# Kernel tuning notes

Measured on AMD Instinct MI355X. Metric: run time of the kernel, lower is better.

Reference implementation:

```python
import math
import jax, jax.numpy as jnp
from jax import lax

D_MODEL = 2048
BATCH = 1
SEQ = 16384
DEPTH = 4
DEC_BATCH = 8
DEC_SEQ = 64
PAST_LEN = 2048

CHUNK = 64
N_MIXERS = 3
ROPE_THETA = 10000.0
EPS = 1e-6

A_HD = 64
A_VD = 2 * A_HD
A_HEADS = D_MODEL // A_VD
A_W = A_HEADS * A_VD
Q_BLOCK = 128

R_DK = 256
R_HEADS = D_MODEL // R_DK
R_DV = 2 * R_DK
R_QK = R_HEADS * R_DK
R_V = R_HEADS * R_DV

M_CHUNK = 128
M_GROUPS = 8
M_W = 2 * D_MODEL
M_GD = M_W // M_GROUPS

N_A = (DEPTH + 2) // 3
N_B = (DEPTH + 1) // 3
N_C = DEPTH // 3


def rms_norm(x, w):
    xf = x.astype(jnp.float32)
    y = xf * lax.rsqrt(jnp.mean(xf * xf, axis=-1, keepdims=True) + EPS)
    return (y * w.astype(jnp.float32)).astype(x.dtype)


def rms_norm_plain(x):
    xf = x.astype(jnp.float32)
    return xf * lax.rsqrt(jnp.mean(xf * xf, axis=-1, keepdims=True) + EPS)


def split_heads(x, heads):
    return x.reshape(x.shape[:-1] + (heads, x.shape[-1] // heads))


def rope(x, pos):
    d = x.shape[-1]
    inv = ROPE_THETA ** (-jnp.arange(0, d, 2, dtype=jnp.float32) / d)
    ang = pos.astype(jnp.float32)[:, None] * inv[None, :]
    cos = jnp.cos(ang)[None, :, None, :]
    sin = jnp.sin(ang)[None, :, None, :]
    xf = x.astype(jnp.float32)
    x1, x2 = xf[..., : d // 2], xf[..., d // 2:]
    return jnp.concatenate([x1 * cos - x2 * sin, x2 * cos + x1 * sin], axis=-1).astype(x.dtype)


def diff_lambda(lq1, lk1, lq2, lk2, lam_init):
    f = lambda a: a.astype(jnp.float32)
    return jnp.exp(jnp.sum(f(lq1) * f(lk1))) - jnp.exp(jnp.sum(f(lq2) * f(lk2))) + lam_init


def diff_project(h, pos, w_in, q_gain, k_gain):
    z = h @ w_in
    q, k, v, g = jnp.split(z, 4, axis=-1)
    q = rope(rms_norm(split_heads(q, 2 * A_HEADS), q_gain), pos)
    k = rope(rms_norm(split_heads(k, 2 * A_HEADS), k_gain), pos)
    v = split_heads(v, A_HEADS)
    return q, k, v, g


def diff_attend(q, k, v, q_pos, k_pos, lam):
    b, t = q.shape[:2]
    s_len = k.shape[1]
    sc = jnp.einsum('bthd,bshd->bhts', q.astype(jnp.float32), k.astype(jnp.float32)) * (A_HD ** -0.5)
    visible = k_pos[None, :] < ((q_pos // CHUNK + 1) * CHUNK)[:, None]
    sc = jnp.where(visible[None, None], sc, -jnp.inf)
    p = jax.nn.softmax(sc, axis=-1).reshape(b, A_HEADS, 2, t, s_len)
    a = p[:, :, 0] - lam * p[:, :, 1]
    return jnp.einsum('bhts,bshe->bthe', a, v.astype(jnp.float32))


def diff_output(o, g, sub_gain, lam_init, w_out):
    o = rms_norm(o, sub_gain) * (1.0 - lam_init)
    o = o.reshape(o.shape[:2] + (A_W,)).astype(g.dtype) * jax.nn.silu(g)
    return o @ w_out


def diff_attn_prompt(h, pos, w_in, w_out, q_gain, k_gain, lam, lam_init, sub_gain):
    q, k, v, g = diff_project(h, pos, w_in, q_gain, k_gain)
    b, s = h.shape[:2]
    nb = s // Q_BLOCK
    qb = jnp.moveaxis(q.reshape(b, nb, Q_BLOCK, 2 * A_HEADS, A_HD), 1, 0)
    pb = pos.reshape(nb, Q_BLOCK)
    o = lax.map(lambda blk: diff_attend(blk[0], k, v, blk[1], pos, lam), (qb, pb))
    o = jnp.moveaxis(o, 0, 1).reshape(b, s, A_HEADS, A_VD)
    return diff_output(o, g, sub_gain, lam_init, w_out), k, v


def diff_attn_sample(h, pos, k_past, v_past, w_in, w_out, q_gain, k_gain, lam, lam_init, sub_gain):
    q, k, v, g = diff_project(h, pos, w_in, q_gain, k_gain)
    k_all = jnp.concatenate([k_past.astype(k.dtype), k], axis=1)
    v_all = jnp.concatenate([v_past.astype(v.dtype), v], axis=1)
    k_pos = jnp.arange(k_all.shape[1], dtype=jnp.int32)
    o = diff_attend(q, k_all, v_all, pos, k_pos, lam)
    return diff_output(o, g, sub_gain, lam_init, w_out), k, v


def ret_log_gamma():
    return jnp.log1p(-(2.0 ** (-5.0 - jnp.arange(R_HEADS, dtype=jnp.float32))))


def ret_project(h, pos, w_in):
    z = h @ w_in
    q, k, v, g = jnp.split(z, [R_QK, 2 * R_QK, 2 * R_QK + R_V], axis=-1)
    q = rope(split_heads(q, R_HEADS), pos)
    k = rope(split_heads(k, R_HEADS), pos) * (R_DK ** -0.5)
    v = split_heads(v, R_HEADS)
    return q, k, v, g


def retention_chunk(state, q, k, v):
    L = q.shape[1]
    lg = ret_log_gamma()
    idx = jnp.arange(L, dtype=jnp.float32)
    diff = idx[:, None] - idx[None, :]
    decay = jnp.where(diff >= 0, jnp.exp(lg[:, None, None] * jnp.maximum(diff, 0.0)), 0.0)
    qf, kf, vf = q.astype(jnp.float32), k.astype(jnp.float32), v.astype(jnp.float32)
    inner = jnp.einsum('bihd,bjhd->bhij', qf, kf) * decay[None]
    o = jnp.einsum('bhij,bjhe->bihe', inner, vf)
    cross_decay = jnp.exp(lg[None, :] * (idx[:, None] + 1.0))
    o = o + jnp.einsum('bihd,bhde->bihe', qf, state) * cross_decay[None, :, :, None]
    k_decay = jnp.exp(lg[:, None] * (L - 1.0 - idx[None, :]))
    new_state = state * jnp.exp(lg * L)[None, :, None, None] + jnp.einsum('bjhd,bjhe,hj->bhde', kf, vf, k_decay)
    return new_state, o


def ret_output(o, g, w_out):
    o = rms_norm_plain(o)
    o = o.reshape(o.shape[:2] + (R_V,)).astype(g.dtype) * jax.nn.silu(g)
    return o @ w_out


def retention_prompt(h, pos, w_in, w_out):
    q, k, v, g = ret_project(h, pos, w_in)
    b, s = h.shape[:2]
    nc = s // CHUNK
    to_chunks = lambda a: jnp.moveaxis(a.reshape((b, nc, CHUNK) + a.shape[2:]), 1, 0)
    s0 = jnp.zeros((b, R_HEADS, R_DK, R_DV), jnp.float32)
    s_fin, o = lax.scan(lambda st, xs: retention_chunk(st, xs[0], xs[1], xs[2]), s0,
                        (to_chunks(q), to_chunks(k), to_chunks(v)))
    o = jnp.moveaxis(o, 0, 1).reshape(b, s, R_HEADS, R_DV)
    return ret_output(o, g, w_out), s_fin


def retention_sample(h, pos, state, w_in, w_out):
    q, k, v, g = ret_project(h, pos, w_in)
    s_new, o = retention_chunk(state.astype(jnp.float32), q, k, v)
    return ret_output(o, g, w_out), s_new


def cmlp_branch(h, w_in, w_out, v_gain, w_s, b_s, chunk_len):
    z = h @ w_in
    u, v, g = jnp.split(z, 3, axis=-1)
    v = rms_norm(jax.nn.gelu(v), v_gain)
    b, s = h.shape[:2]
    nc = s // chunk_len
    vc = v.reshape(b, nc, chunk_len, M_GROUPS, M_GD)
    w = jnp.tril(w_s[:, :chunk_len, :chunk_len])
    mix = jnp.einsum('gij,bcjgd->bcigd', w, vc) + b_s[:, :chunk_len].T[None, None, :, :, None]
    y = jax.nn.gelu(u) * mix.reshape(b, s, M_W).astype(u.dtype) * jax.nn.silu(g)
    return y @ w_out, v


def setup_inputs(seed: int = 0) -> dict:
    key = jax.random.key(seed)
    ks = jax.random.split(key, 24)
    nrm = lambda k, shape, scale: jax.random.normal(k, shape, jnp.float32) * scale
    gain = lambda k, shape: 1.0 + 0.01 * jax.random.normal(k, shape, jnp.float32)
    return {
        "x_prompt": nrm(ks[0], (BATCH, SEQ, D_MODEL), 1.0),
        "x_sample": nrm(ks[1], (DEC_BATCH, DEC_SEQ, D_MODEL), 1.0),
        "cache_k_attn": nrm(ks[2], (N_A, DEC_BATCH, PAST_LEN, 2 * A_HEADS, A_HD), 1.0),
        "cache_v_attn": nrm(ks[3], (N_A, DEC_BATCH, PAST_LEN, A_HEADS, A_VD), 1.0),
        "state_ret": nrm(ks[4], (N_B, DEC_BATCH, R_HEADS, R_DK, R_DV), 0.1),
        "norm_w": gain(ks[5], (DEPTH, D_MODEL)),
        "a_w_in": nrm(ks[6], (N_A, D_MODEL, 4 * A_W), D_MODEL ** -0.5),
        "a_w_out": nrm(ks[7], (N_A, A_W, D_MODEL), A_W ** -0.5),
        "a_q_gain": gain(ks[8], (N_A, A_HD)),
        "a_k_gain": gain(ks[9], (N_A, A_HD)),
        "a_lam_q1": nrm(ks[10], (N_A, A_HD), 0.1),
        "a_lam_k1": nrm(ks[11], (N_A, A_HD), 0.1),
        "a_lam_q2": nrm(ks[12], (N_A, A_HD), 0.1),
        "a_lam_k2": nrm(ks[13], (N_A, A_HD), 0.1),
        "a_sub_gain": gain(ks[14], (N_A, A_VD)),
        "r_w_in": nrm(ks[15], (N_B, D_MODEL, 2 * R_QK + 2 * R_V), D_MODEL ** -0.5),
        "r_w_out": nrm(ks[16], (N_B, R_V, D_MODEL), R_V ** -0.5),
        "c_w_in": nrm(ks[17], (N_C, D_MODEL, 3 * M_W), D_MODEL ** -0.5),
        "c_w_out": nrm(ks[18], (N_C, M_W, D_MODEL), M_W ** -0.5),
        "c_v_gain": gain(ks[19], (N_C, M_W)),
        "c_w_s": nrm(ks[20], (N_C, M_GROUPS, M_CHUNK, M_CHUNK), M_CHUNK ** -0.5),
        "c_b_s": 1.0 + nrm(ks[21], (N_C, M_GROUPS, M_CHUNK), 0.1),
    }


def reference(x_prompt, x_sample, cache_k_attn, cache_v_attn, state_ret, norm_w,
              a_w_in, a_w_out, a_q_gain, a_k_gain, a_lam_q1, a_lam_k1, a_lam_q2, a_lam_k2, a_sub_gain,
              r_w_in, r_w_out, c_w_in, c_w_out, c_v_gain, c_w_s, c_b_s):
    hp, hs = x_prompt, x_sample
    s_len = x_prompt.shape[1]
    dec_len = x_sample.shape[1]
    past = cache_k_attn.shape[2]
    pos_p = jnp.arange(s_len, dtype=jnp.int32)
    pos_s = past + jnp.arange(dec_len, dtype=jnp.int32)

    kp_l, vp_l, ks_l, vs_l = [], [], [], []
    sp_l, ss_l, vm_l = [], [], []
    for i in range(DEPTH):
        kind = i % N_MIXERS
        j = i // N_MIXERS
        np_in = rms_norm(hp, norm_w[i])
        ns_in = rms_norm(hs, norm_w[i])
        if kind == 0:
            lam_init = 0.8 - 0.6 * math.exp(-0.3 * i)
            lam = diff_lambda(a_lam_q1[j], a_lam_k1[j], a_lam_q2[j], a_lam_k2[j], lam_init)
            yp, kp, vp = diff_attn_prompt(np_in, pos_p, a_w_in[j], a_w_out[j], a_q_gain[j], a_k_gain[j],
                                          lam, lam_init, a_sub_gain[j])
            ys, kn, vn = diff_attn_sample(ns_in, pos_s, cache_k_attn[j], cache_v_attn[j], a_w_in[j], a_w_out[j],
                                          a_q_gain[j], a_k_gain[j], lam, lam_init, a_sub_gain[j])
            kp_l.append(kp); vp_l.append(vp); ks_l.append(kn); vs_l.append(vn)
        elif kind == 1:
            yp, st_p = retention_prompt(np_in, pos_p, r_w_in[j], r_w_out[j])
            ys, st_s = retention_sample(ns_in, pos_s, state_ret[j], r_w_in[j], r_w_out[j])
            sp_l.append(st_p); ss_l.append(st_s)
        else:
            yp, _ = cmlp_branch(np_in, c_w_in[j], c_w_out[j], c_v_gain[j], c_w_s[j], c_b_s[j], M_CHUNK)
            ys, v_s = cmlp_branch(ns_in, c_w_in[j], c_w_out[j], c_v_gain[j], c_w_s[j], c_b_s[j], dec_len)
            vm_l.append(v_s)
        hp = hp + yp.astype(hp.dtype)
        hs = hs + ys.astype(hs.dtype)

    return (hp, hs, jnp.stack(kp_l), jnp.stack(vp_l), jnp.stack(ks_l), jnp.stack(vs_l),
            jnp.stack(sp_l), jnp.stack(ss_l), jnp.stack(vm_l))
```

## Files before the change

kernel.hip:

```cpp
#include <hip/hip_runtime.h>
#include <cstdio>
#include <cstdint>

__device__ __forceinline__ int lane_now() { int l; asm volatile("v_mbcnt_lo_u32_b32 %0, -1, 0\n\tv_mbcnt_hi_u32_b32 %0, -1, %0" : "=v"(l)); return l; }
namespace pg8 {
#define PG8_LAS __attribute__((address_space(3)))
typedef unsigned short bf16_t;
typedef short bf16x8 __attribute__((ext_vector_type(8)));
typedef float f32x4 __attribute__((ext_vector_type(4)));
typedef unsigned u32x4 __attribute__((ext_vector_type(4)));
constexpr int BM = 256, BK = 64, HALF = 128, HTB = HALF * BK * 2, STAGE_BYTES = 8 * HTB, NXCD = 8, WGM = 8;

__host__ __device__ __forceinline__ int lds_byte(int r, int c) { const int st = (r >> 4) * 2 + (c >> 5), rr = r & 15, cc = c & 31, ob = rr * 64 + cc * 2; return st * 1024 + (ob ^ (((ob >> 9) & 1) << 5)); }
__host__ __device__ __forceinline__ void stage_rc(int b, int& R, int& C) { const int st = b / 1024, sb = b % 1024, swz = sb ^ (((sb >> 9) & 1) << 5); R = (st >> 1) * 16 + swz / 64; C = (st & 1) * 32 + (swz % 64) / 2; }
__host__ __device__ __forceinline__ int perm32(int rho) { const int n = rho >> 4, i = rho & 15; return 8 * (i >> 2) + 4 * n + (i & 3); }

struct Unit { int pm, pn; const char* a; const char* b; };
struct GemmP { int lda, ldb, nt; };

struct StaticOrder {
    int nM, nN, nwg, G, c; const char* A; const char* B; size_t ta, tb;
    __host__ __device__ void init(int nM_, int nN_, int G_, int c_, const void* A_, const void* B_, int lda, int ldb) { nM = nM_; nN = nN_; nwg = nM * nN; G = G_; c = c_; A = (const char*)A_; B = (const char*)B_; ta = (size_t)BM * lda * 2; tb = (size_t)BM * ldb * 2; }
    __host__ __device__ bool next(int i, Unit& u) const {
        const long L = (long)i * G + c; if (L >= nwg) return false;
// ... 349 lines not shown
}
__device__ __forceinline__ int tw_chunks(int K, int N) { return (K / 64) * (N / 32) / 64; }
__device__ __forceinline__ void tw_run(Frame& F, const float* W, int K, int N, bf16* WT, int c, const float* ksc = nullptr) {
    LAS float* scr = (LAS float*)(F.lds + RING_OFF + F.wave * 16384);
#pragma unroll 1
    for (int i = 0; i < 8; ++i) p0_transpose_item(W, K, N, WT, scr, c * 64 + F.wave * 8 + i, F.lane, ksc);
}
constexpr int CC_CHUNKS = 2 * (NB * PAST * DM / 4) / 8192;
__device__ __forceinline__ void cc_run(Frame& F, const float* ck, const float* cv, bf16* KC, bf16* VC, int c) {
    const size_t nvec = (size_t)NB * PAST * DM / 4;
#pragma unroll 4
    for (int k = 0; k < 16; ++k) { const size_t i = (size_t)c * 8192 + k * NTHR + F.tid;
        const bool isv = i >= nvec; const size_t e = (isv ? i - nvec : i) * 4; const size_t brow = e / DM, col = e % DM, b = brow / PAST, t = brow % PAST;
        const f32x4 x = *(const GAS f32x4*)((isv ? cv : ck) + e); v2u o; o.x = pk2(x.x, x.y); o.y = pk2(x.z, x.w);
        *(GAS v2u*)((isv ? VC : KC) + ((b * KCROWS + t) * DM + col)) = o; }
}
constexpr int TR_CHUNKS = MP * 128 / 8192;
__device__ __forceinline__ void tr_run(Frame& F, float* tab, int c) {
#pragma unroll 1
    for (int k = 0; k < 16; ++k) { const size_t e = (size_t)c * 8192 + k * NTHR + F.tid; float cs, sn; rope_cs((int)(e >> 7), (int)(e & 127), 128, cs, sn); tab[2 * e] = cs; tab[2 * e + 1] = sn; }
}
__device__ __forceinline__ int row_pos(int row) { return row < MP ? row : PAST + ((row - MP) & 63); }

struct EpiAIn {
    static constexpr int BMODE = 2;
    pg8::bf16_t *Qs, *KP, *VP, *KC, *VC, *GA; float *okp, *ovp, *oks, *ovs; const float* tab; const float* qg; const float* kg; const float* ssq;
    __device__ __forceinline__ void operator()(const pg8::f32x4 (&acc)[2][2][4][2], const pg8::Unit& u, int wr, int wc, int fr, int fq) const {
        { const int l_ = lane_now(); fr = l_ & 15; fq = l_ >> 4; }
        const int pn = u.pn, pm = u.pm, typ = pn >> 3, cl = ((pn & 7) * 4 + wc) * 64 + 8 * fq; float rs[2][4]; row_rstd(ssq, pm, wr, fr, fq, rs);
        float g1[8], g2[8];
        if (typ < 2) { const float* gp = (typ == 0 ? qg : kg) + 8 * fq; const pg8::f32x4 a = *(const pg8::f32x4*)gp, b = *(const pg8::f32x4*)(gp + 4), c = *(const pg8::f32x4*)(gp + 32), d = *(const pg8::f32x4*)(gp + 36);
#pragma unroll
            for (int e = 0; e < 4; ++e) { g1[e] = a[e]; g1[4 + e] = b[e]; g2[e] = c[e]; g2[4 + e] = d[e]; } }
#pragma unroll
        for (int ai = 0; ai < 2; ++ai)
#pragma unroll
          for (int mp = 0; mp < 2; ++mp) {
            pg8::f32x4 tq[4][4];
            if (typ < 2) {
#pragma unroll
                for (int m = 2 * mp; m < 2 * mp + 2; ++m) { const int i_ = ai * 128 + wr * 64 + m * 16 + fr; const int pos_ = pm < 64 ? pm * 256 + i_ : PAST + (i_ & 63); const float* tp_ = tab + ((size_t)pos_ * 32 + 8 * fq) * 2;
#pragma unroll
                    for (int q4 = 0; q4 < 4; ++q4) tq[m][q4] = *(const pg8::f32x4*)(tp_ + 4 * q4); } }
#pragma unroll
            for (int m = 2 * mp; m < 2 * mp + 2; ++m) {
                const int i = ai * 128 + wr * 64 + m * 16 + fr; const size_t row = (size_t)pm * 256 + i;
                float x1[8], x2[8];
#pragma unroll
                for (int e = 0; e < 4; ++e) { x1[e] = acc[ai][0][m][0][e] * rs[ai][m]; x1[4 + e] = acc[ai][0][m][1][e] * rs[ai][m]; x2[e] = acc[ai][1][m][0][e] * rs[ai][m]; x2[4 + e] = acc[ai][1][m][1][e] * rs[ai][m]; }
                size_t drow; pg8::bf16_t* dk; pg8::bf16_t* dv; float* fk; float* fv;
                if (pm < 64) { drow = row; dk = KP; dv = VP; fk = okp + row * DM; fv = ovp + row * DM; }
                else { const int s_ = (int)(row - MP); drow = (size_t)(s_ >> 6) * KCROWS + PAST + (s_ & 63); dk = KC; dv = VC; fk = oks + (size_t)s_ * DM; fv = ovs + (size_t)s_ * DM; }
                if (typ < 2) {
                    float ss = 0.f;
#pragma unroll
                    for (int k = 0; k < 8; ++k) ss += x1[k] * x1[k] + x2[k] * x2[k];
                    ss += __shfl_xor(ss, 16); ss += __shfl_xor(ss, 32);
                    const float rstd = 1.f / sqrtf(ss * (1.f / 64.f) + EPS);
                    float o1[8], o2[8];
#pragma unroll
                    for (int q4 = 0; q4 < 4; ++q4) { const pg8::f32x4 t = tq[m][q4];
#pragma unroll
                        for (int z = 0; z < 2; ++z) { const int k = 2 * q4 + z; const float c = t[2 * z], s = t[2 * z + 1], y1 = x1[k] * rstd * g1[k], y2 = x2[k] * rstd * g2[k]; o1[k] = y1 * c - y2 * s; o2[k] = y2 * c + y1 * s; } }
                    if (typ == 0) { v4u w1, w2;
                        w1.x = pk2(o1[0] * C2, o1[1] * C2); w1.y = pk2(o1[2] * C2, o1[3] * C2); w1.z = pk2(o1[4] * C2, o1[5] * C2); w1.w = pk2(o1[6] * C2, o1[7] * C2);
                        w2.x = pk2(o2[0] * C2, o2[1] * C2); w2.y = pk2(o2[2] * C2, o2[3] * C2); w2.z = pk2(o2[4] * C2, o2[5] * C2); w2.w = pk2(o2[6] * C2, o2[7] * C2);
                        *(v4u*)(Qs + row * DM + cl) = w1; *(v4u*)(Qs + row * DM + cl + 32) = w2;
                    } else { v4u w1, w2;
                        w1.x = pk2(o1[0], o1[1]); w1.y = pk2(o1[2], o1[3]); w1.z = pk2(o1[4], o1[5]); w1.w = pk2(o1[6], o1[7]);
                        w2.x = pk2(o2[0], o2[1]); w2.y = pk2(o2[2], o2[3]); w2.z = pk2(o2[4], o2[5]); w2.w = pk2(o2[6], o2[7]);
                        *(v4u*)(dk + drow * DM + cl) = w1; *(v4u*)(dk + drow * DM + cl + 32) = w2;
                        *(pg8::f32x4*)(fk + cl) = (pg8::f32x4){o1[0], o1[1], o1[2], o1[3]}; *(pg8::f32x4*)(fk + cl + 4) = (pg8::f32x4){o1[4], o1[5], o1[6], o1[7]};
                        *(pg8::f32x4*)(fk + cl + 32) = (pg8::f32x4){o2[0], o2[1], o2[2], o2[3]}; *(pg8::f32x4*)(fk + cl + 36) = (pg8::f32x4){o2[4], o2[5], o2[6], o2[7]}; }
                } else { v4u w1, w2;
                    w1.x = pk2(x1[0], x1[1]); w1.y = pk2(x1[2], x1[3]); w1.z = pk2(x1[4], x1[5]); w1.w = pk2(x1[6], x1[7]);
                    w2.x = pk2(x2[0], x2[1]); w2.y = pk2(x2[2], x2[3]); w2.z = pk2(x2[4], x2[5]); w2.w = pk2(x2[6], x2[7]);
                    if (typ == 2) { *(v4u*)(dv + drow * DM + cl) = w1; *(v4u*)(dv + drow * DM + cl + 32) = w2;
                        *(pg8::f32x4*)(fv + cl) = (pg8::f32x4){x1[0], x1[1], x1[2], x1[3]}; *(pg8::f32x4*)(fv + cl + 4) = (pg8::f32x4){x1[4], x1[5], x1[6], x1[7]};
                        *(pg8::f32x4*)(fv + cl + 32) = (pg8::f32x4){x2[0], x2[1], x2[2], x2[3]}; *(pg8::f32x4*)(fv + cl + 36) = (pg8::f32x4){x2[4], x2[5], x2[6], x2[7]}; }
                    else { *(v4u*)(GA + row * DM + cl) = w1; *(v4u*)(GA + row * DM + cl + 32) = w2; }
                }
                if (m & 1) asm volatile("" ::: "memory");
            }
        }
    }
};
__device__ __forceinline__ void attn_table(Frame& F, float* tab) {
    const size_t gt = (size_t)F.bid * NTHR + F.tid, NG = (size_t)F.G * NTHR;
    for (size_t e = gt; e < (size_t)MP * 32; e += NG) { float c, s; rope_cs((int)(e >> 5), (int)(e & 31), 32, c, s); tab[2 * e] = c; tab[2 * e + 1] = s; }
}
namespace dattn {
typedef short bf16x8 __attribute__((ext_vector_type(8)));
typedef short s16x4 __attribute__((ext_vector_type(4)));
typedef short v4i16_t __attribute__((ext_vector_type(4)));
typedef float f32x16 __attribute__((ext_vector_type(16)));
typedef unsigned u32x4 __attribute__((ext_vector_type(4)));
typedef __attribute__((address_space(3))) const char* lds_cptr;
constexpr int RINGB = 98304, WSF_OFF = RINGB, XCHB = 18432, STP = 144;
__device__ __forceinline__ int crow(int r, int hi) { return (r & 3) + 8 * (r >> 2) + 4 * hi; }
__device__ __forceinline__ void glds16(const void* gsrc, unsigned lds_dst) { unsigned keep;
    asm volatile("s_mov_b32 %0, m0\n\ts_mov_b32 m0, %2\n\ts_nop 0\n\tglobal_load_lds_dwordx4 %1, off\n\ts_mov_b32 m0, %0" : "=&s"(keep) : "v"(gsrc), "s"(lds_dst) : "memory"); }
typedef float f32x2_t __attribute__((ext_vector_type(2))); typedef __bf16 bf16x2_t __attribute__((ext_vector_type(2)));
__device__ __forceinline__ unsigned cvtpk_s(float lo, float hi) { f32x2_t v = {lo, hi}; bf16x2_t b = __builtin_convertvector(v, bf16x2_t); return __builtin_bit_cast(unsigned, b); }
#define DA_WAIT_BAR(N) asm volatile("s_waitcnt vmcnt(" #N ") lgkmcnt(0)\n\ts_barrier" ::: "memory")
__device__ __forceinline__ s16x4 vtr(lds_cptr p) { return __builtin_bit_cast(s16x4, __builtin_amdgcn_ds_read_tr16_b64_v4i16((__attribute__((address_space(3))) v4i16_t*)p)); }
struct Unit { const bf16* Q; const bf16* K; const bf16* V; const bf16* G; bf16* AO; int NT; int full; int dma0; };

constexpr int KSLOT = 16384, VSLOT = 16384, VRING = 3 * KSLOT;
#define DA_SBAR() __builtin_amdgcn_sched_barrier(0)
#define DA_PIN(x) asm volatile("" : "+v"(x))
#define DA_MFMA(a, b, c) __builtin_amdgcn_mfma_f32_32x32x16_bf16(a, b, c, 0, 0, 0)
struct DmaJob { const bf16* kp; const bf16* vp; unsigned kd0, kd1, vd0, vd1; };
__device__ __forceinline__ void dma_piece(const DmaJob& j, int i) { if (i == 0) glds16(j.kp, j.kd0); else if (i == 1) glds16(j.kp + 64, j.kd1); else if (i == 2) glds16(j.vp, j.vd0); else glds16(j.vp + 64, j.vd1); }
template <bool QK, bool PV, int VAR>
__device__ __forceinline__ void step(lds_cptr kpn, lds_cptr vp, const bf16x8 (&qr)[4], bf16x8 (&kf)[8], f32x16 (&o)[4], u32x4 (&pw)[4], float& l_reg, const DmaJob& dj) {
    f32x16 C0 = f32x16{}, C1 = f32x16{};
    s16x4 vlo[4], vhi[4];
    if constexpr (!QK) { dma_piece(dj, 0); dma_piece(dj, 1); dma_piece(dj, 2); dma_piece(dj, 3); }
#define DA_FOFF(f) ((((f) & 3) * 4096) + (((f) >> 2) * 1024))
#pragma unroll
    for (int a = 0; a < 8; ++a) {
        if constexpr (PV) { if (a >= 4) { if (VAR != 4) { vlo[a - 4] = vtr(vp + DA_FOFF(a - 4)); vhi[a - 4] = vtr(vp + DA_FOFF(a - 4) + 512); } else { vlo[a - 4] = s16x4{1, 2, 3, 4}; vhi[a - 4] = s16x4{5, 6, 7, 8}; } DA_SBAR(); } }
        if constexpr (QK) {
            if (a & 1) C1 = (a < 2) ? DA_MFMA(kf[a], qr[a >> 1], f32x16{}) : DA_MFMA(kf[a], qr[a >> 1], C1);
            else       C0 = (a < 2) ? DA_MFMA(kf[a], qr[a >> 1], f32x16{}) : DA_MFMA(kf[a], qr[a >> 1], C0);
            if (a < 4) dma_piece(dj, a);
            DA_SBAR();
        }
    }
    u32x4 pwn[4]; pwn[0] = u32x4{}; pwn[1] = u32x4{}; pwn[2] = u32x4{}; pwn[3] = u32x4{};
    float s0 = 0.f, s1 = 0.f;
#pragma unroll
    for (int p = 0; p < 16; ++p) {
        if constexpr (PV) {
            const bf16x8 vf = (bf16x8){vlo[p & 3][0], vlo[p & 3][1], vlo[p & 3][2], vlo[p & 3][3], vhi[p & 3][0], vhi[p & 3][1], vhi[p & 3][2], vhi[p & 3][3]};
            if (VAR != 3) o[p & 3] = DA_MFMA(__builtin_bit_cast(bf16x8, pw[p >> 2]), vf, o[p & 3]); else { o[p & 3][0] += __builtin_bit_cast(float, (int)vf[0] | ((int)vf[4] << 16)); }
            if (p < 12 && VAR != 4) { vlo[p & 3] = vtr(vp + DA_FOFF(p + 4)); vhi[p & 3] = vtr(vp + DA_FOFF(p + 4) + 512); }
        }
        if constexpr (QK) {
            float e0, e1;
            if (VAR == 2) { if (p < 8) { e0 = C0[2 * p]; e1 = C0[2 * p + 1]; } else { e0 = C1[2 * p - 16]; e1 = C1[2 * p - 15]; } }
            else if (p < 8) { e0 = __builtin_amdgcn_exp2f(C0[2 * p]); e1 = __builtin_amdgcn_exp2f(C0[2 * p + 1]); }
            else       { e0 = __builtin_amdgcn_exp2f(C1[2 * p - 16]); e1 = __builtin_amdgcn_exp2f(C1[2 * p - 15]); }
            s0 += e0; s1 += e1; pwn[p >> 2][p & 3] = cvtpk_s(e0, e1);
            DA_PIN(s0); DA_PIN(s1); DA_PIN(pwn[p >> 2]);
            if (p >= 8 && VAR != 6) { const int j = p - 8; kf[j] = *(const __attribute__((address_space(3))) bf16x8*)(kpn + (j >> 1) * 2048 + (j & 1) * 512); }
        }
        DA_SBAR();
    }
    if constexpr (QK) { l_reg += s0 + s1; pw[0] = pwn[0]; pw[1] = pwn[1]; pw[2] = pwn[2]; pw[3] = pwn[3]; }
#undef DA_FOFF
}

template <int VAR>
__device__ __forceinline__ void attn_unit(const Unit& u, char* shm, float lam, float one_m_li, const float* sub_gain, int tid) {
    asm volatile("" : "+v"(tid));
    const int lane = tid & 63, r32 = lane & 31, hi = lane >> 5; const int wid = __builtin_amdgcn_readfirstlane(tid >> 6), s = wid >> 2, g = wid & 3;
    const int NT = u.NT; const int wt = u.full ? (g < 2 ? NT - 1 : NT) : (g < 2 ? NT : 0);
    const unsigned lds0 = (unsigned)(uintptr_t)shm;
    float* wsf = (float*)(shm + WSF_OFF) + wid * 64;
    const bf16* ksrc = u.K + (long)lane * DM + wid * 8;
    const bf16* vsrc = u.V + (long)(16 * (wid & 3) + (lane >> 2)) * DM + (wid >> 2) * 32 + (lane & 3) * 8;
    const unsigned kdst = lds0 + wid * 1024, vdst = lds0 + VRING + wid * 1024;
#define DA_DMA_K(t, slot) do { const int tt_ = u.dma0 ? 0 : (t) < NT ? (t) : NT - 1; const bf16* kp_ = ksrc + (long)tt_ * 64 * DM; \
        glds16(kp_, (unsigned)__builtin_amdgcn_readfirstlane(kdst + (slot) * KSLOT)); glds16(kp_ + 64, (unsigned)__builtin_amdgcn_readfirstlane(kdst + 8192 + (slot) * KSLOT)); } while (0)
#define DA_DMA_V(t, slot) do { const int tt_ = u.dma0 ? 0 : (t) < NT ? (t) : NT - 1; const bf16* vp_ = vsrc + (long)tt_ * 64 * DM; \
        glds16(vp_, (unsigned)__builtin_amdgcn_readfirstlane(vdst + (slot) * VSLOT)); glds16(vp_ + 64, (unsigned)__builtin_amdgcn_readfirstlane(vdst + 8192 + (slot) * VSLOT)); } while (0)
    const lds_cptr shm3 = (lds_cptr)shm;
    const lds_cptr kp0 = shm3 + s * 8192 + hi * 1024 + r32 * 16;
    const lds_cptr vp0 = shm3 + VRING + ((lane >> 4) & 1) * 32 + (lane & 3) * 8 + (4 * hi + ((lane & 15) >> 2)) * 64;
    DA_DMA_K(0, 0); DA_DMA_K(1, 1); DA_DMA_K(2, 2); DA_DMA_V(0, 0);
    bf16x8 qr[4];
    { const bf16* Qw = u.Q + (long)(32 * g + r32) * DM + s * 64;
#pragma unroll
      for (int d0 = 0; d0 < 4; ++d0) qr[d0] = (wt > 0) ? *reinterpret_cast<const bf16x8*>(Qw + d0 * 16 + hi * 8) : (bf16x8){0, 0, 0, 0, 0, 0, 0, 0}; }
    asm volatile("" : "+v"(qr[0]), "+v"(qr[1]), "+v"(qr[2]), "+v"(qr[3]));
    f32x16 o[4]; o[0] = f32x16{}; o[1] = f32x16{}; o[2] = f32x16{}; o[3] = f32x16{};
    float l_reg = 0.f;
    u32x4 pw[4]; pw[0] = u32x4{}; pw[1] = u32x4{}; pw[2] = u32x4{}; pw[3] = u32x4{};
    DA_WAIT_BAR(0);
    bf16x8 kf[8];
#pragma unroll
    for (int j = 0; j < 8; ++j) kf[j] = *(const __attribute__((address_space(3))) bf16x8*)(kp0 + (j >> 1) * 2048 + (j & 1) * 512);
    int ks_cur = 0  , vs_prev = 2  ;
#define DA_TOP(t) \
        DA_WAIT_BAR(4);                                          \
        const int ks_next = (ks_cur == 2) ? 0 : ks_cur + 1, vs_cur = (vs_prev == 2) ? 0 : vs_prev + 1, vs_next = (vs_cur == 2) ? 0 : vs_cur + 1; \
        DmaJob dj; { const int tk_ = ((t) + 3) < NT ? ((t) + 3) : NT - 1, tv_ = ((t) + 1) < NT ? ((t) + 1) : NT - 1; dj.kp = ksrc + (long)tk_ * 64 * DM; dj.vp = vsrc + (long)tv_ * 64 * DM; \
          dj.kd0 = (unsigned)__builtin_amdgcn_readfirstlane(kdst + ks_cur * KSLOT); dj.kd1 = dj.kd0 + 8192u; dj.vd0 = (unsigned)__builtin_amdgcn_readfirstlane(vdst + vs_next * VSLOT); dj.vd1 = dj.vd0 + 8192u; }     \
        const lds_cptr kpn = kp0 + ks_next * KSLOT; const lds_cptr vp = vp0 + vs_prev * VSLOT; (void)kpn; (void)vp
#define DA_ROT() do { ks_cur = ks_next; vs_prev = vs_cur; } while (0)
    int t = 0;
    { DA_TOP(0); if (wt > 0) step<true, false, VAR>(kpn, vp, qr, kf, o, pw, l_reg, dj); else { dma_piece(dj, 0); dma_piece(dj, 1); dma_piece(dj, 2); dma_piece(dj, 3); } DA_ROT(); t = 1; }
    for (; t < wt; ++t) { DA_TOP(t); step<true, true, VAR>(kpn, vp, qr, kf, o, pw, l_reg, dj); DA_ROT(); }
    if (wt > 0) { DA_TOP(t); step<false, true, VAR>(kpn, vp, qr, kf, o, pw, l_reg, dj); DA_ROT(); ++t; }
    for (; t <= NT; ++t) { DA_TOP(t); dma_piece(dj, 0); dma_piece(dj, 1); dma_piece(dj, 2); dma_piece(dj, 3); DA_ROT(); }
#undef DA_TOP
#undef DA_ROT
    { auto rr = __builtin_amdgcn_permlane32_swap(__float_as_uint(l_reg), __float_as_uint(l_reg), false, false); l_reg = __uint_as_float(rr[0]) + __uint_as_float(rr[1]); }
    if (hi == 0) wsf[r32] = l_reg;
    DA_WAIT_BAR(0);
    float rli[16];
#pragma unroll
    for (int r = 0; r < 16; ++r) { const float lq = wsf[crow(r, hi)]; rli[r] = (s == 0 ? 1.f : -lam) / lq; }
    int le = lane; asm volatile("" : "+v"(le));
    const int r32e = le & 31, hie = le >> 5;
    float* xch = (float*)(shm + g * XCHB);
    if (s == 1 && wt > 0) {
#pragma unroll
        for (int db = 0; db < 4; ++db)
#pragma unroll
            for (int r = 0; r < 16; ++r) xch[(db * 16 + r) * 64 + le] = o[db][r] * rli[r];
    }
    DA_WAIT_BAR(0);
    if (s == 0 && wt > 0) {
#pragma unroll
        for (int db = 0; db < 4; ++db)
#pragma unroll
            for (int r = 0; r < 16; ++r) o[db][r] = o[db][r] * rli[r] + xch[(db * 16 + r) * 64 + le];
        asm volatile("s_waitcnt lgkmcnt(0)" ::: "memory");
#pragma unroll
        for (int db = 0; db < 4; ++db)
#pragma unroll
            for (int r = 0; r < 16; ++r) xch[crow(r, hie) * STP + 32 * db + r32e] = o[db][r];
        asm volatile("s_waitcnt lgkmcnt(0)" ::: "memory");
        const int row = le >> 1, half = le & 1;
        float v[64]; float ss = 0.f;
#pragma unroll
        for (int k = 0; k < 16; ++k) { const f32x4 x = *(const f32x4*)(xch + row * STP + half * 64 + 4 * k); v[4 * k] = x.x; v[4 * k + 1] = x.y; v[4 * k + 2] = x.z; v[4 * k + 3] = x.w; ss += (x.x * x.x + x.y * x.y) + (x.z * x.z + x.w * x.w); }
        ss += __shfl_xor(ss, 1);
        const float sc = one_m_li / sqrtf(ss * (1.f / 128.f) + EPS);
        const bf16* gp = u.G + (long)(32 * g + row) * DM + half * 64; bf16* op = u.AO + (long)(32 * g + row) * DM + half * 64; const float* sg = sub_gain + half * 64;
#pragma unroll
        for (int k = 0; k < 8; ++k) { const v4u g4 = *(const v4u*)(gp + 8 * k); const f32x4 ga = *(const f32x4*)(sg + 8 * k), gb = *(const f32x4*)(sg + 8 * k + 4);
            const float gg[8] = {bflo(g4.x), bfhi(g4.x), bflo(g4.y), bfhi(g4.y), bflo(g4.z), bfhi(g4.z), bflo(g4.w), bfhi(g4.w)};
            const float gn[8] = {ga.x, ga.y, ga.z, ga.w, gb.x, gb.y, gb.z, gb.w}; float y[8];
#pragma unroll
            for (int e = 0; e < 8; ++e) y[e] = v[8 * k + e] * sc * gn[e] * silu_f(gg[e]);
            v4u w; w.x = pk2(y[0], y[1]); w.y = pk2(y[2], y[3]); w.z = pk2(y[4], y[5]); w.w = pk2(y[6], y[7]);
            *(v4u*)(op + 8 * k) = w; }
    }
    DA_WAIT_BAR(0);
#undef DA_DMA_K
#undef DA_DMA_V
}
}
template <int VAR = 0>
__device__ __forceinline__ void attn_fast(Frame& F, const bf16* Qs, const bf16* KP, const bf16* VP, const bf16* KC, const bf16* VC, const bf16* GA  , bf16* AO,
                                          float lam, float one_m_li, const float* sub_gain, int dma0 = 0) {
    const int NU = 2048 + 16 * NB;
    const bool xcd = (F.G == 256);
    for (int i = 0;; ++i) {
        int qb, h, b = -1;
        if (xcd) { const int x = F.bid & 7, r = F.bid >> 3;
            if (i < 8) { h = x + 8 * (i >> 2); const int rr = (i == 0) ? (r ^ 8) : r; qb = 127 - ((i & 3) * 32 + ((i & 1) ? 31 - rr : rr)); }
            else if (i == 8 && (r & 8) == 0) { const int sb = (r & 7) + ((r >> 4) << 3); h = x + 8 * (sb >> 3); b = sb & 7; qb = 0; }
            else break;
        } else { const int idx = i * F.G + ((i & 1) ? F.G - 1 - F.bid : F.bid); if (idx >= NU) break;
            if (idx < 2048) { qb = 127 - (idx >> 4); h = idx & 15; } else { const int j = idx - 2048; b = j >> 4; h = j & 15; qb = 0; } }
        dattn::Unit u; u.dma0 = dma0;
        if (b < 0) { const long row0 = 128L * qb;
            u.Q = Qs + row0 * DM + h * 128; u.K = KP + h * 128; u.V = VP + h * 128; u.G = GA + row0 * DM + h * 128; u.AO = AO + row0 * DM + h * 128; u.NT = 2 * qb + 2; u.full = 1; }
        else { const long row0 = MP + 64L * b;
            u.Q = Qs + row0 * DM + h * 128; u.K = KC + (long)b * KCROWS * DM + h * 128; u.V = VC + (long)b * KCROWS * DM + h * 128; u.G = GA + row0 * DM + h * 128; u.AO = AO + row0 * DM + h * 128; u.NT = KCROWS / 64; u.full = 0; }
        dattn::attn_unit<VAR>(u, (char*)F.lds + RING_OFF, lam, one_m_li, sub_gain, F.tid);
    }
}
constexpr int RBLK = 72;
__device__ __forceinline__ float ret_lg2(int h) { return log2f(1.f - exp2f(-5.f - (float)h)); }
struct EpiRet {
    static constexpr int BMODE = 0;
    pg8::bf16_t* QP; pg8::bf16_t* KN; pg8::bf16_t* KT; pg8::bf16_t* VS; pg8::bf16_t* RG; const float* tab; const float* ssq;
    __device__ __forceinline__ void operator()(const pg8::f32x4 (&acc)[2][2][4][2], const pg8::Unit& u, int wr, int wc, int fr, int fq) const {
        { const int l_ = lane_now(); fr = l_ & 15; fq = l_ >> 4; }
        const int pn = u.pn, pm = u.pm; float rs[2][4]; row_rstd(ssq, pm, wr, fr, fq, rs);
#pragma unroll
        for (int ai = 0; ai < 2; ++ai)
#pragma unroll
            for (int m = 0; m < 4; ++m) {
                const int i = ai * 128 + wr * 64 + m * 16 + fr; const size_t row = (size_t)pm * 256 + i;
                const int J = pm < 64 ? pm : 64 + 4 * (pm - 64) + (i >> 6), jj = pm < 64 ? i : (i & 63), pos = pm < 64 ? (int)row : PAST + (i & 63);
                if (pn < 16) {
                    const int h = pn & 7; const bool isk = pn >= 8; const float sc = isk ? 0.0625f : 1.f;
#pragma unroll
                    for (int n = 0; n < 2; ++n) { const int c1 = wc * 32 + n * 16 + 4 * fq;
                        const pg8::f32x4 t0 = *(const pg8::f32x4*)(tab + ((size_t)pos * 128 + c1) * 2), t1 = *(const pg8::f32x4*)(tab + ((size_t)pos * 128 + c1) * 2 + 4);
                        const pg8::f32x4 x1 = acc[ai][0][m][n] * rs[ai][m], x2 = acc[ai][1][m][n] * rs[ai][m];
                        const float cs[4] = {t0[0], t0[2], t1[0], t1[2]}, sn[4] = {t0[1], t0[3], t1[1], t1[3]}; float o1[4], o2[4];
#pragma unroll
                        for (int e = 0; e < 4; ++e) { o1[e] = (x1[e] * cs[e] - x2[e] * sn[e]) * sc; o2[e] = (x2[e] * cs[e] + x1[e] * sn[e]) * sc; }
                        v2u w1, w2; w1.x = pk2(o1[0], o1[1]); w1.y = pk2(o1[2], o1[3]); w2.x = pk2(o2[0], o2[1]); w2.y = pk2(o2[2], o2[3]);
                        if (!isk) { pg8::bf16_t* p = QP + row * 4096 + h * 512 + 256 + c1; *(v2u*)p = w1; *(v2u*)(p + 128) = w2; }
                        else { pg8::bf16_t* p = KN + row * 2048 + h * 256 + c1; *(v2u*)p = w1; *(v2u*)(p + 128) = w2;
                            pg8::bf16_t* t = KT + ((size_t)(J * 8 + h) * 256 + c1) * 256 + jj;
#pragma unroll
                            for (int e = 0; e < 4; ++e) { t[(size_t)e * 256] = (pg8::bf16_t)f2bf(o1[e]); t[(size_t)(128 + e) * 256] = (pg8::bf16_t)f2bf(o2[e]); } } }
                } else if (pn < 32) {
                    const int h = (pn - 16) >> 1, half = (pn - 16) & 1; const float f = exp2f(-(float)(1 + jj) * ret_lg2(h)) * rs[ai][m];
#pragma unroll
                    for (int bj = 0; bj < 2; ++bj)
#pragma unroll
                        for (int n = 0; n < 2; ++n) { const int dv = half * 256 + bj * 128 + wc * 32 + n * 16 + 4 * fq; pg8::bf16_t* t = VS + ((size_t)(J * 8 + h) * 512 + dv) * 512 + jj;
#pragma unroll
                            for (int e = 0; e < 4; ++e) t[(size_t)e * 512] = (pg8::bf16_t)f2bf(acc[ai][bj][m][n][e] * f); }
                } else {
#pragma unroll
                    for (int bj = 0; bj < 2; ++bj)
#pragma unroll
                        for (int n = 0; n < 2; ++n) { const int c = (pn - 32) * 256 + bj * 128 + wc * 32 + n * 16 + 4 * fq; const pg8::f32x4 x = acc[ai][bj][m][n] * rs[ai][m];
                            v2u w; w.x = pk2(x[0], x[1]); w.y = pk2(x[2], x[3]); *(v2u*)(RG + row * 4096 + c) = w; }
                }
            }
    }
};
__device__ __forceinline__ size_t ret_row0(int J) { return J < 64 ? (size_t)256 * J : (size_t)MP + 64 * (J - 64); }
struct RetQKOrder {
    int G, c; const char* QP; const char* KN;
    __device__ __forceinline__ bool next(int i, pg8::Unit& u) const { const int L = i * G + c; if (L >= RBLK * 8) return false; const int J = L >> 3, h = L & 7; const size_t r0 = ret_row0(J);
        u.pm = J; u.pn = h; u.a = QP + (r0 * 4096 + h * 512 + 256) * 2; u.b = KN + (r0 * 2048 + h * 256) * 2; return true; }
    __device__ __forceinline__ void a_ready(const pg8::Unit&) const {}
    __device__ __forceinline__ void done(const pg8::Unit&) const {}
};
struct EpiRetQK {
    static constexpr int BMODE = 1;
    pg8::bf16_t* QP;
    __device__ __forceinline__ void operator()(const pg8::f32x4 (&acc)[2][2][4][2], const pg8::Unit& u, int wr, int wc, int fr, int fq) const {
        { const int l_ = lane_now(); fr = l_ & 15; fq = l_ >> 4; }
        const int J = u.pm, h = u.pn, nv = J < 64 ? 256 : 64; const size_t r0 = ret_row0(J);
#pragma unroll
        for (int ai = 0; ai < 2; ++ai)
#pragma unroll
            for (int m = 0; m < 4; ++m) { const int i = ai * 128 + wr * 64 + m * 16 + fr;
                if (i < nv) {
#pragma unroll
                    for (int bj = 0; bj < 2; ++bj) { const int j0 = bj * 128 + wc * 32 + 8 * fq; const pg8::f32x4 v0 = acc[ai][bj][m][0], v1 = acc[ai][bj][m][1]; float x[8] = {v0[0], v0[1], v0[2], v0[3], v1[0], v1[1], v1[2], v1[3]};
#pragma unroll
                        for (int k = 0; k < 8; ++k) x[k] = (j0 + k <= i) ? x[k] : 0.f;
                        v4u w; w.x = pk2(x[0], x[1]); w.y = pk2(x[2], x[3]); w.z = pk2(x[4], x[5]); w.w = pk2(x[6], x[7]);
                        *(v4u*)(QP + (r0 + i) * 4096 + h * 512 + j0) = w; } } }
    }
};
struct RetOOrder {
    int G, c; const char* QP; const char* VS;
    __device__ __forceinline__ bool next(int i, pg8::Unit& u) const { const int L = i * G + c; if (L >= RBLK * 16) return false; const int J = L >> 4, r = L & 15, h = r >> 1, half = r & 1; const size_t r0 = ret_row0(J);
        u.pm = J; u.pn = r; u.a = QP + (r0 * 4096 + h * 512) * 2; u.b = VS + (((size_t)(J * 8 + h) * 512 + half * 256) * 512) * 2; return true; }
    __device__ __forceinline__ void a_ready(const pg8::Unit&) const {}
    __device__ __forceinline__ void done(const pg8::Unit&) const {}
};
struct EpiRetO {
// ... 314 lines not shown
```

Before: 8.610 ms.

## Software-pipeline diff-attention tile loop with ping-pong score buffers

Replaces the per-tile step in the differential-attention inner loop with step2. step2 computes QK scores and their exp2 for the next tile into one pair of accumulators, while the packed probabilities of the previous tile feed the PV MFMAs. The loop is unrolled by two so the two accumulator pairs alternate without copies, with a prologue and epilogue for odd tile counts. The aim is to overlap the exp and softmax work with matrix work. The cost is extra register pressure from two more f32x16 pairs, and the VAR-specific paths of the old step are dropped.

```diff
diff --git a/kernel.hip b/kernel.hip
--- a/kernel.hip
+++ b/kernel.hip
@@ -525,6 +525,49 @@
 #undef DA_FOFF
 }
 
+template <bool QK, bool PV>
+__device__ __forceinline__ void step2(lds_cptr kpn, lds_cptr vp, const bf16x8 (&qr)[4], bf16x8 (&kf)[8], f32x16 (&o)[4], u32x4 (&pw)[4], float& l_reg, const DmaJob& dj,
+                                      f32x16& Cn0, f32x16& Cn1, const f32x16& Pp0, const f32x16& Pp1) {
+    s16x4 vlo[4], vhi[4];
+#define DA_FOFF(f) ((((f) & 3) * 4096) + (((f) >> 2) * 1024))
+    if constexpr (!QK) { dma_piece(dj, 0); dma_piece(dj, 1); dma_piece(dj, 2); dma_piece(dj, 3); }
+    float s0 = 0.f, s1 = 0.f;
+#pragma unroll
+    for (int a = 0; a < 8; ++a) {
+        if constexpr (PV) { if (a >= 4) { vlo[a - 4] = vtr(vp + DA_FOFF(a - 4)); vhi[a - 4] = vtr(vp + DA_FOFF(a - 4) + 512); DA_SBAR(); } }
+        if constexpr (QK) {
+            if (a & 1) Cn1 = (a < 2) ? DA_MFMA(kf[a], qr[a >> 1], f32x16{}) : DA_MFMA(kf[a], qr[a >> 1], Cn1);
+            else       Cn0 = (a < 2) ? DA_MFMA(kf[a], qr[a >> 1], f32x16{}) : DA_MFMA(kf[a], qr[a >> 1], Cn0);
+            if (a < 4) dma_piece(dj, a);
+        }
+        if constexpr (PV) {
+            float x0, x1, x2, x3;
+            if (a < 4) { x0 = Pp0[4 * a]; x1 = Pp0[4 * a + 1]; x2 = Pp0[4 * a + 2]; x3 = Pp0[4 * a + 3]; }
+            else       { x0 = Pp1[4 * a - 16]; x1 = Pp1[4 * a - 15]; x2 = Pp1[4 * a - 14]; x3 = Pp1[4 * a - 13]; }
+            s0 += x0; s1 += x1; s0 += x2; s1 += x3;
+            pw[(2 * a) >> 2][(2 * a) & 3] = cvtpk_s(x0, x1); pw[(2 * a + 1) >> 2][(2 * a + 1) & 3] = cvtpk_s(x2, x3);
+            DA_PIN(s0); DA_PIN(s1); DA_PIN(pw[(2 * a) >> 2]);
+        }
+        if constexpr (QK || PV) DA_SBAR();
+    }
+    if constexpr (PV) l_reg += s0 + s1;
+#pragma unroll
+    for (int p = 0; p < 16; ++p) {
+        if constexpr (PV) {
+            const bf16x8 vf = (bf16x8){vlo[p & 3][0], vlo[p & 3][1], vlo[p & 3][2], vlo[p & 3][3], vhi[p & 3][0], vhi[p & 3][1], vhi[p & 3][2], vhi[p & 3][3]};
+            o[p & 3] = DA_MFMA(__builtin_bit_cast(bf16x8, pw[p >> 2]), vf, o[p & 3]);
+            if (p < 12) { vlo[p & 3] = vtr(vp + DA_FOFF(p + 4)); vhi[p & 3] = vtr(vp + DA_FOFF(p + 4) + 512); }
+        }
+        if constexpr (QK) {
+            if (p < 8) { Cn0[2 * p] = __builtin_amdgcn_exp2f(Cn0[2 * p]); Cn0[2 * p + 1] = __builtin_amdgcn_exp2f(Cn0[2 * p + 1]); DA_PIN(Cn0); }
+            else       { Cn1[2 * p - 16] = __builtin_amdgcn_exp2f(Cn1[2 * p - 16]); Cn1[2 * p - 15] = __builtin_amdgcn_exp2f(Cn1[2 * p - 15]); DA_PIN(Cn1); }
+            if (p >= 8) { const int j = p - 8; kf[j] = *(const __attribute__((address_space(3))) bf16x8*)(kpn + (j >> 1) * 2048 + (j & 1) * 512); }
+        }
+        if constexpr (QK || PV) DA_SBAR();
+    }
+#undef DA_FOFF
+}
+
 template <int VAR>
 __device__ __forceinline__ void attn_unit(const Unit& u, char* shm, float lam, float one_m_li, const float* sub_gain, int tid) {
     asm volatile("" : "+v"(tid));
@@ -563,11 +606,20 @@
           dj.kd0 = (unsigned)__builtin_amdgcn_readfirstlane(kdst + ks_cur * KSLOT); dj.kd1 = dj.kd0 + 8192u; dj.vd0 = (unsigned)__builtin_amdgcn_readfirstlane(vdst + vs_next * VSLOT); dj.vd1 = dj.vd0 + 8192u; }     \
         const lds_cptr kpn = kp0 + ks_next * KSLOT; const lds_cptr vp = vp0 + vs_prev * VSLOT; (void)kpn; (void)vp
 #define DA_ROT() do { ks_cur = ks_next; vs_prev = vs_cur; } while (0)
+    f32x16 pA0 = f32x16{}, pA1 = f32x16{}, pB0 = f32x16{}, pB1 = f32x16{};
+#define DA_IDLE() do { dma_piece(dj, 0); dma_piece(dj, 1); dma_piece(dj, 2); dma_piece(dj, 3); } while (0)
     int t = 0;
-    { DA_TOP(0); if (wt > 0) step<true, false, VAR>(kpn, vp, qr, kf, o, pw, l_reg, dj); else { dma_piece(dj, 0); dma_piece(dj, 1); dma_piece(dj, 2); dma_piece(dj, 3); } DA_ROT(); t = 1; }
-    for (; t < wt; ++t) { DA_TOP(t); step<true, true, VAR>(kpn, vp, qr, kf, o, pw, l_reg, dj); DA_ROT(); }
-    if (wt > 0) { DA_TOP(t); step<false, true, VAR>(kpn, vp, qr, kf, o, pw, l_reg, dj); DA_ROT(); ++t; }
-    for (; t <= NT; ++t) { DA_TOP(t); dma_piece(dj, 0); dma_piece(dj, 1); dma_piece(dj, 2); dma_piece(dj, 3); DA_ROT(); }
+    const bool odd = ((wt - 1) & 1) != 0;
+    { DA_TOP(0); if (wt > 0) { if (odd) step2<true, false>(kpn, vp, qr, kf, o, pw, l_reg, dj, pB0, pB1, pA0, pA1); else step2<true, false>(kpn, vp, qr, kf, o, pw, l_reg, dj, pA0, pA1, pB0, pB1); } else DA_IDLE(); DA_ROT(); }
+    t = 1;
+    if (wt > 0 && odd) { DA_TOP(t); step2<true, true>(kpn, vp, qr, kf, o, pw, l_reg, dj, pA0, pA1, pB0, pB1); DA_ROT(); ++t; }
+    for (; t + 1 < wt; t += 2) {
+        { DA_TOP(t);     step2<true, true>(kpn, vp, qr, kf, o, pw, l_reg, dj, pB0, pB1, pA0, pA1); DA_ROT(); }
+        { DA_TOP(t + 1); step2<true, true>(kpn, vp, qr, kf, o, pw, l_reg, dj, pA0, pA1, pB0, pB1); DA_ROT(); }
+    }
+    if (wt > 0) { DA_TOP(t); step2<false, true>(kpn, vp, qr, kf, o, pw, l_reg, dj, pB0, pB1, pA0, pA1); DA_ROT(); ++t; }
+    for (; t <= NT; ++t) { DA_TOP(t); DA_IDLE(); DA_ROT(); }
+#undef DA_IDLE
 #undef DA_TOP
 #undef DA_ROT
     { auto rr = __builtin_amdgcn_permlane32_swap(__float_as_uint(l_reg), __float_as_uint(l_reg), false, false); l_reg = __uint_as_float(rr[0]) + __uint_as_float(rr[1]); }
```

Result: faster. 8.429 ms (-2.1%).
